# Kernel optimization log

Measured on AMD Instinct MI355X. Metric: run time of the kernel, lower is better.

Reference implementation:

```python
import math
import jax, jax.numpy as jnp
from jax import lax
import numpy as np

D_MODEL = 1024
BATCH = 8
SEQ = 2048
DEPTH = 2

MOBA_HEADS = 8
HEAD_DIM = 64
MOBA_BLOCK = 256
MOBA_TOPK = 3
MOBA_Q_CHUNK = 16
MLA_HEADS = 8
MLA_Q_LORA = 384
MLA_KV_LORA = 256
MLA_NOPE = 64
MLA_ROPE = 32
MLA_V = 64
ROPE_THETA = 10000.0
DIFF_HEADS = 4
DIFF_QK = 64
DIFF_V = 2 * DIFF_QK
PLE_DIM = 256
Q_BLOCK = 128
NORM_EPS = 1e-5
NEG = -1e30

MOBA_W = MOBA_HEADS * HEAD_DIM
MLA_W = MLA_HEADS * MLA_V
DIFF_W = DIFF_HEADS * DIFF_V
DIFF_QK_W = DIFF_HEADS * 2 * DIFF_QK
IN_SIZES = (MOBA_W, MOBA_W, MOBA_W, MOBA_W,
            MLA_Q_LORA, MLA_KV_LORA, MLA_ROPE, MLA_W,
            DIFF_QK_W, DIFF_QK_W, DIFF_W, DIFF_W)
IN_WIDTH = sum(IN_SIZES)
N_BRANCH = 3
ALPHA = (2 * DEPTH) ** 0.25
BETA = (8 * DEPTH) ** -0.25


def _split_points():
    return [int(v) for v in np.cumsum(np.array(IN_SIZES))[:-1]]


def _alibi_slopes():
    n = MOBA_HEADS + DIFF_HEADS
    s = 2.0 ** (-8.0 * (np.arange(n) + 1) / n)
    diff_idx = np.arange(DIFF_HEADS) * (n // DIFF_HEADS)
    moba_idx = np.setdiff1d(np.arange(n), diff_idx)
    return (jnp.asarray(s[moba_idx], dtype=jnp.float32),
            jnp.asarray(s[diff_idx], dtype=jnp.float32))


def _rmsnorm(x, g, eps=1e-6):
    xf = x.astype(jnp.float32)
    y = xf * lax.rsqrt(jnp.mean(xf * xf, axis=-1, keepdims=True) + eps)
    return (y * g.astype(jnp.float32)).astype(x.dtype)


def _layernorm(x, g, b):
    xf = x.astype(jnp.float32)
    mu = jnp.mean(xf, axis=-1, keepdims=True)
    var = jnp.mean(jnp.square(xf - mu), axis=-1, keepdims=True)
    y = (xf - mu) * lax.rsqrt(var + NORM_EPS)
    return (y * g.astype(jnp.float32) + b.astype(jnp.float32)).astype(x.dtype)


def _rope(t, pos):
    d = t.shape[-1]
    freqs = ROPE_THETA ** (-jnp.arange(0, d, 2, dtype=jnp.float32) / d)
    ang = pos.astype(jnp.float32)[:, None] * freqs[None, :]
    cos, sin = jnp.cos(ang), jnp.sin(ang)
    tf = t.astype(jnp.float32)
    t1, t2 = tf[..., : d // 2], tf[..., d // 2:]
    return jnp.concatenate([t1 * cos - t2 * sin, t1 * sin + t2 * cos], axis=-1).astype(t.dtype)


def _split_heads(t, n):
    B, S, _ = t.shape
    return t.reshape(B, S, n, -1).transpose(0, 2, 1, 3)


def _merge_heads(t):
    B, H, S, d = t.shape
    return t.transpose(0, 2, 1, 3).reshape(B, S, H * d)


def moba_attention(q, k, v, slopes):
    B, H, S, dh = q.shape
    blk = MOBA_BLOCK
    nb = -(-S // blk)
    s_pad = nb * blk
    padw = ((0, 0), (0, 0), (0, s_pad - S), (0, 0))
    kp = jnp.pad(k, padw)
    vp = jnp.pad(v, padw)
    kb = kp.reshape(B, H, nb, blk, dh)
    vb = vp.reshape(B, H, nb, blk, dh)
    kmean = jnp.mean(kb.astype(jnp.float32), axis=3)
    pos = jnp.arange(S)
    gate = jnp.einsum('bhsd,bhnd->bhsn', q.astype(jnp.float32), kmean)
    past = jnp.arange(nb)[None, :] < (pos // blk)[:, None]
    gate = jnp.where(past, gate, -jnp.inf)
    kk = min(MOBA_TOPK, nb)
    _, sel = lax.top_k(gate, kk)

    C = MOBA_Q_CHUNK
    nc = S // C
    qc = q.reshape(B, H, nc, C, dh).transpose(2, 0, 1, 3, 4)
    selc = sel.reshape(B, H, nc, C, kk).transpose(2, 0, 1, 3, 4)
    bi = jnp.arange(B)[:, None, None, None]
    hi = jnp.arange(H)[None, :, None, None]
    scale = dh ** -0.5
    offs = jnp.arange(blk)

    def one(args):
        qi, si, c = args
        qpos = c * C + jnp.arange(C)
        ob = (c * C) // blk
        kg = kb[bi, hi, si]
        vg = vb[bi, hi, si]
        s_sel = jnp.einsum('bhqd,bhqjkd->bhqjk', qi, kg).astype(jnp.float32) * scale
        kpos_sel = si[..., None] * blk + offs
        dist_sel = (qpos[None, None, :, None, None] - kpos_sel).astype(jnp.float32)
        s_sel = s_sel - slopes[None, :, None, None, None] * dist_sel
        valid = jnp.arange(kk)[None, :] < (qpos // blk)[:, None]
        s_sel = jnp.where(valid[None, None, :, :, None], s_sel, NEG)
        ko = lax.dynamic_slice_in_dim(kp, ob * blk, blk, axis=2)
        vo = lax.dynamic_slice_in_dim(vp, ob * blk, blk, axis=2)
        dist_own = (qpos[:, None] - (ob * blk + offs)[None, :]).astype(jnp.float32)
        s_own = jnp.einsum('bhqd,bhkd->bhqk', qi, ko).astype(jnp.float32) * scale
        s_own = s_own - slopes[None, :, None, None] * dist_own
        s_own = jnp.where(dist_own >= 0, s_own, NEG)
        s_all = jnp.concatenate([s_sel.reshape(B, H, C, kk * blk), s_own], axis=-1)
        pr = jax.nn.softmax(s_all, axis=-1).astype(v.dtype)
        p_sel = pr[..., : kk * blk].reshape(B, H, C, kk, blk)
        p_own = pr[..., kk * blk:]
        return (jnp.einsum('bhqjk,bhqjkd->bhqd', p_sel, vg)
                + jnp.einsum('bhqk,bhkd->bhqd', p_own, vo))

    out = lax.map(one, (qc, selc, jnp.arange(nc)))
    return out.transpose(1, 2, 0, 3, 4).reshape(B, H, S, dh)


def mla_attention(q, k, v):
    B, H, S, dq = q.shape
    nq = S // Q_BLOCK
    scale = dq ** -0.5
    qb = q.reshape(B, H, nq, Q_BLOCK, dq).transpose(2, 0, 1, 3, 4)
    kpos = jnp.arange(S)

    def one(args):
        qi, i = args
        qpos = i * Q_BLOCK + jnp.arange(Q_BLOCK)
        s = jnp.einsum('bhqd,bhkd->bhqk', qi, k).astype(jnp.float32) * scale
        s = jnp.where(kpos[None, :] <= qpos[:, None], s, NEG)
        pr = jax.nn.softmax(s, axis=-1).astype(v.dtype)
        return jnp.einsum('bhqk,bhkd->bhqd', pr, v)

    out = lax.map(one, (qb, jnp.arange(nq)))
    return out.transpose(1, 2, 0, 3, 4).reshape(B, H, S, -1)


def diff_attention(q, k, v, slopes, lam):
    B, H, S = q.shape[:3]
    nq = S // Q_BLOCK
    scale = DIFF_QK ** -0.5
    qb = q.reshape(B, H, nq, Q_BLOCK, 2, DIFF_QK).transpose(2, 0, 1, 3, 4, 5)
    kpos = jnp.arange(S)

    def one(args):
        qi, i = args
        qpos = i * Q_BLOCK + jnp.arange(Q_BLOCK)
        dist = (qpos[:, None] - kpos[None, :]).astype(jnp.float32)
        s = jnp.einsum('bhqcd,bhkcd->bhcqk', qi, k).astype(jnp.float32) * scale
        s = s - slopes[None, :, None, None, None] * dist
        s = jnp.where(dist >= 0, s, NEG)
        pr = jax.nn.softmax(s, axis=-1)
        a = (pr[:, :, 0] - lam * pr[:, :, 1]).astype(v.dtype)
        return jnp.einsum('bhqk,bhkd->bhqd', a, v)

    out = lax.map(one, (qb, jnp.arange(nq)))
    return out.transpose(1, 2, 0, 3, 4).reshape(B, H, S, -1)


def _layer(x, p_i, li, w_in, gq, gkv, w_uq, w_ukv, lam_p, subln_g, w_a, w_b, w_c,
           w_m, b_m, w_o, ln_g, ln_b, w_pg, w_p, slopes_a, slopes_c):
    B, S, D = x.shape
    pos = jnp.arange(S)
    h = x @ w_in
    (a_q, a_k, a_v, a_z, b_cq, b_ckv, b_kr, b_z,
     c_q, c_k, c_v, c_z) = jnp.split(h, _split_points(), axis=-1)

    ya = moba_attention(_split_heads(a_q, MOBA_HEADS), _split_heads(a_k, MOBA_HEADS),
                        _split_heads(a_v, MOBA_HEADS), slopes_a)
    ya = _merge_heads(ya) * jax.nn.silu(a_z)

    cq = _rmsnorm(b_cq, gq)
    ckv = _rmsnorm(b_ckv, gkv)
    qh = _split_heads(cq @ w_uq, MLA_HEADS)
    q_b = jnp.concatenate([qh[..., :MLA_NOPE], _rope(qh[..., MLA_NOPE:], pos)], axis=-1)
    kvh = _split_heads(ckv @ w_ukv, MLA_HEADS)
    k_rope = _rope(b_kr[:, None], pos)
    k_b = jnp.concatenate([kvh[..., :MLA_NOPE],
                           jnp.broadcast_to(k_rope, (B, MLA_HEADS, S, MLA_ROPE))], axis=-1)
    yb = mla_attention(q_b, k_b, kvh[..., MLA_NOPE:])
    yb = _merge_heads(yb) * jax.nn.silu(b_z)

    lam_init = 0.8 - 0.6 * math.exp(-0.3 * li)
    lf = lam_p.astype(jnp.float32)
    lam = (jnp.exp(jnp.sum(lf[0] * lf[1])) - jnp.exp(jnp.sum(lf[2] * lf[3])) + lam_init)
    qc = c_q.reshape(B, S, DIFF_HEADS, 2, DIFF_QK).transpose(0, 2, 1, 3, 4)
    kc = c_k.reshape(B, S, DIFF_HEADS, 2, DIFF_QK).transpose(0, 2, 1, 3, 4)
    yc = diff_attention(qc, kc, _split_heads(c_v, DIFF_HEADS), slopes_c, lam)
    yc = _rmsnorm(yc, subln_g, eps=1e-5) * (1.0 - lam_init)
    yc = _merge_heads(yc) * jax.nn.silu(c_z)

    g = jax.nn.sigmoid(x @ w_m + b_m)
    ga, gb, gc = jnp.split(g, N_BRANCH, axis=-1)
    merged = ga * (ya @ w_a) + gb * (yb @ w_b) + gc * (yc @ w_c)
    out = merged @ w_o

    r = ALPHA * x + out
    r = r + jax.nn.sigmoid(r @ w_pg) * (p_i @ w_p)
    return _layernorm(r, ln_g, ln_b)


def setup_inputs(seed: int = 0) -> dict:
    key = jax.random.key(seed)
    ks = jax.random.split(key, 20)
    f32 = jnp.float32

    def nrm(k, shape, scale):
        return jax.random.normal(k, shape, f32) * scale

    L, D = DEPTH, D_MODEL
    return {
        'x': nrm(ks[0], (BATCH, SEQ, D), 1.0),
        'p': nrm(ks[1], (L, BATCH, SEQ, PLE_DIM), 1.0),
        'w_in': nrm(ks[2], (L, D, IN_WIDTH), D ** -0.5),
        'mla_q_norm_g': 1.0 + nrm(ks[3], (L, MLA_Q_LORA), 0.01),
        'mla_kv_norm_g': 1.0 + nrm(ks[4], (L, MLA_KV_LORA), 0.01),
        'mla_w_uq': nrm(ks[5], (L, MLA_Q_LORA, MLA_HEADS * (MLA_NOPE + MLA_ROPE)), MLA_Q_LORA ** -0.5),
        'mla_w_ukv': nrm(ks[6], (L, MLA_KV_LORA, MLA_HEADS * (MLA_NOPE + MLA_V)), MLA_KV_LORA ** -0.5),
        'diff_lambda': nrm(ks[7], (L, 4, DIFF_QK), 0.1),
        'diff_subln_g': 1.0 + nrm(ks[8], (L, DIFF_V), 0.01),
        'w_branch_a': nrm(ks[9], (L, MOBA_W, D), BETA * MOBA_W ** -0.5),
        'w_branch_b': nrm(ks[10], (L, MLA_W, D), BETA * MLA_W ** -0.5),
        'w_branch_c': nrm(ks[11], (L, DIFF_W, D), BETA * DIFF_W ** -0.5),
        'w_merge': nrm(ks[12], (L, D, N_BRANCH * D), D ** -0.5),
        'b_merge': nrm(ks[13], (L, N_BRANCH * D), 0.01),
        'w_out': nrm(ks[14], (L, D, D), BETA * D ** -0.5),
        'ln_g': 1.0 + nrm(ks[15], (L, D), 0.01),
        'ln_b': nrm(ks[16], (L, D), 0.01),
        'w_ple_gate': nrm(ks[17], (L, D, D), D ** -0.5),
        'w_ple': nrm(ks[18], (L, PLE_DIM, D), BETA * PLE_DIM ** -0.5),
    }


def reference(x, p, w_in, mla_q_norm_g, mla_kv_norm_g, mla_w_uq, mla_w_ukv, diff_lambda,
              diff_subln_g, w_branch_a, w_branch_b, w_branch_c, w_merge, b_merge, w_out,
              ln_g, ln_b, w_ple_gate, w_ple):
    slopes_a, slopes_c = _alibi_slopes()
    h = x
    for i in range(DEPTH):
        h = _layer(h, p[i], i, w_in[i], mla_q_norm_g[i], mla_kv_norm_g[i], mla_w_uq[i],
                   mla_w_ukv[i], diff_lambda[i], diff_subln_g[i], w_branch_a[i], w_branch_b[i],
                   w_branch_c[i], w_merge[i], b_merge[i], w_out[i], ln_g[i], ln_b[i],
                   w_ple_gate[i], w_ple[i], slopes_a, slopes_c)
    return h
```

## Files before the change

kernel.hip:

```cpp
#include <hip/hip_runtime.h>
#include <hip/hip_cooperative_groups.h>
#include <cstdio>
#include <cstdint>
namespace cg = cooperative_groups;
#ifndef REP_ATT
#define REP_ATT 1
#endif
#ifndef REP_P1
#define REP_P1 1
#endif
#ifndef REP_P0
#define REP_P0 1
#endif

#define LAS __attribute__((address_space(3)))
#define DI __device__ __forceinline__
typedef unsigned short bf16_t;
typedef short bf16x8 __attribute__((ext_vector_type(8)));
typedef short s16x4 __attribute__((ext_vector_type(4)));
typedef float f32x2 __attribute__((ext_vector_type(2)));
typedef float f32x4 __attribute__((ext_vector_type(4)));
typedef float f32x16 __attribute__((ext_vector_type(16)));
typedef unsigned u32x4 __attribute__((ext_vector_type(4)));
typedef unsigned u32x2 __attribute__((ext_vector_type(2)));
// ... 272 lines not shown
#pragma unroll
        for (int ai = 0; ai < 2; ++ai)
#pragma unroll
            for (int m = 0; m < 4; ++m) { bf16_t* rowp = G + (size_t)(row0 + ai * HALF + m * 16) * 3072 + col0;
#pragma unroll
                for (int bj = 0; bj < 2; ++bj) { f32x4 v0 = acc[ai][bj][m][0] + bv[bj][0], v1 = acc[ai][bj][m][1] + bv[bj][1];
#pragma unroll
                    for (int e = 0; e < 4; ++e) { v0[e] = sigm(v0[e]); v1[e] = sigm(v1[e]); }
                    *(u32x4*)(rowp + bj * HALF) = pack8(v0, v1); } }
    }
};
struct EpiMerge {
    const bf16_t* G; bf16_t* MG;
    DI void operator()(const Acc& acc, const Unit& u, int wr, int wc, int fr, int fq) const {
        const int br = u.pn >> 2, pm = u.pm - 64 * br, pn = u.pn & 3;
        const int row0 = pm * BM + wr * 64 + fr, col0 = pn * BM + wc * 32 + 8 * fq;
#pragma unroll
        for (int ai = 0; ai < 2; ++ai)
#pragma unroll
            for (int m = 0; m < 4; ++m) { const size_t row = (size_t)(row0 + ai * HALF + m * 16);
#pragma unroll
                for (int bj = 0; bj < 2; ++bj) { f32x4 g0, g1; unpack8(*(const u32x4*)(G + row * 3072 + br * 1024 + col0 + bj * HALF), g0, g1);
                    f32x4 v0 = acc[ai][bj][m][0] * g0, v1 = acc[ai][bj][m][1] * g1;
                    bf16_t* dst = MG + row * 1024 + col0 + bj * HALF;
                    if (br > 0) { f32x4 p0, p1; unpack8(*(const u32x4*)dst, p0, p1); v0 += p0; v1 += p1; }
                    *(u32x4*)dst = pack8(v0, v1); } }
    }
};
struct EpiR {
    const float* X; float* R; bf16_t* RB;
    DI void operator()(const Acc& acc, const Unit& u, int wr, int wc, int fr, int fq) const {
        const int row0 = u.pm * BM + wr * 64 + fr, col0 = u.pn * BM + wc * 32 + 8 * fq;
#pragma unroll
        for (int ai = 0; ai < 2; ++ai)
#pragma unroll
            for (int m = 0; m < 4; ++m) { const size_t off = (size_t)(row0 + ai * HALF + m * 16) * 1024 + col0;
#pragma unroll
                for (int bj = 0; bj < 2; ++bj) { const f32x4 x0 = *(const f32x4*)(X + off + bj * HALF), x1 = *(const f32x4*)(X + off + bj * HALF + 4);
                    const f32x4 v0 = x0 * ALPHA + acc[ai][bj][m][0], v1 = x1 * ALPHA + acc[ai][bj][m][1];
                    *(f32x4*)(R + off + bj * HALF) = v0; *(f32x4*)(R + off + bj * HALF + 4) = v1;
                    *(u32x4*)(RB + off + bj * HALF) = pack8(v0, v1); } }
    }
};
struct EpiBf {
    bf16_t* O;
    DI void operator()(const Acc& acc, const Unit& u, int wr, int wc, int fr, int fq) const {
        const int row0 = u.pm * BM + wr * 64 + fr, col0 = u.pn * BM + wc * 32 + 8 * fq;
#pragma unroll
        for (int ai = 0; ai < 2; ++ai)
#pragma unroll
            for (int m = 0; m < 4; ++m) { bf16_t* rowp = O + (size_t)(row0 + ai * HALF + m * 16) * 1024 + col0;
#pragma unroll
                for (int bj = 0; bj < 2; ++bj) *(u32x4*)(rowp + bj * HALF) = pack8(acc[ai][bj][m][0], acc[ai][bj][m][1]); }
    }
};
struct EpiR2 {
    float* R; const bf16_t* PP;
    DI void operator()(const Acc& acc, const Unit& u, int wr, int wc, int fr, int fq) const {
        const int row0 = u.pm * BM + wr * 64 + fr, col0 = u.pn * BM + wc * 32 + 8 * fq;
#pragma unroll
        for (int ai = 0; ai < 2; ++ai)
#pragma unroll
            for (int m = 0; m < 4; ++m) { const size_t off = (size_t)(row0 + ai * HALF + m * 16) * 1024 + col0;
#pragma unroll
                for (int bj = 0; bj < 2; ++bj) { f32x4 p0, p1; unpack8(*(const u32x4*)(PP + off + bj * HALF), p0, p1);
                    f32x4 r0 = *(const f32x4*)(R + off + bj * HALF), r1 = *(const f32x4*)(R + off + bj * HALF + 4);
                    const f32x4 a0 = acc[ai][bj][m][0], a1 = acc[ai][bj][m][1];
#pragma unroll
                    for (int e = 0; e < 4; ++e) { r0[e] += sigm(a0[e]) * p0[e]; r1[e] += sigm(a1[e]) * p1[e]; }
                    *(f32x4*)(R + off + bj * HALF) = r0; *(f32x4*)(R + off + bj * HALF + 4) = r1; } }
    }
};
}

DI int crow(int r, int hi) { return (r & 3) + 8 * (r >> 2) + 4 * hi; }
DI s16x4 vtr(LAS const char* p) { typedef short v4i16_t __attribute__((ext_vector_type(4))); return __builtin_bit_cast(s16x4, __builtin_amdgcn_ds_read_tr16_b64_v4i16((LAS v4i16_t*)p)); }
constexpr int AT_SCR = 112 * 1024, AT_KM = 113 * 1024;
constexpr float NEGBIG = -1e30f;
DI float max3f(float a, float b, float c) { return fmaxf(fmaxf(a, b), c); }

template <int DQK, int KW, int DV, int NROWS, bool ALIBI, bool MOBA, bool PIPE, int NSET>
DI void attn_unit(LAS char* lds, const bf16_t* Qp, int ldq, const bf16_t* Kp, int ldk, const bf16_t* Vp, int ldv,
                  const bf16_t* Zp, int ldz, bf16_t* Yp, int ldy, int q0, float sl2, const float* kmp, float lam, const float* subg, float post) {
    constexpr int NTD = NROWS / 64, NS = DQK / 16, ND = DV / 32;
    constexpr int KPITCH = KW * 2 + 16, VPITCH = DV * 2 + 64;
    constexpr int KOFF0 = 0, VOFF0 = 3 * 64 * KPITCH;
    constexpr int KCH = KW / 8, VCH = DV / 8, NKC = 64 * KCH, NVC = 64 * VCH, KPT = (NKC + 511) / 512, VPT = (NVC + 511) / 512;
    static_assert(VOFF0 + 3 * 64 * VPITCH <= AT_SCR, "attention LDS map");
    const int tid = opaque_tid(), lane = tid & 63, r32 = lane & 31, hi = lane >> 5;
    const int wid = __builtin_amdgcn_readfirstlane(tid >> 6);
    const int ro = (NROWS == 256) ? 32 * wid : 32 * (wid & 3);
    const int map = (NROWS == 256) ? 0 : (wid >> 2);
    const int qpos = q0 + ro + r32;
    LAS float* scr = (LAS float*)(lds + AT_SCR) + wid * 32;

    bf16x8 qf[NS];
    { const bf16_t* qrow = Qp + (size_t)qpos * ldq + 64 * map + 8 * hi;
#pragma unroll
      for (int s = 0; s < NS; ++s) qf[s] = *(const bf16x8*)(qrow + 16 * s); }

    unsigned sel = 0xFFu;
    if (MOBA) {
        const int u = q0 >> 8;
        if (u > 3) {
            LAS float* km = (LAS float*)(lds + AT_KM);
            { const int j = tid >> 6, d = tid & 63; if (j < u) km[j * 64 + d] = (kmp[(size_t)(j * 2) * 512 + d] + kmp[(size_t)(j * 2 + 1) * 512 + d]) * (1.f / 256.f); }
            __syncthreads();
            float g[7];
#pragma unroll
            for (int j = 0; j < 7; ++j) { float a = 0.f;
                if (j < u) {
#pragma unroll
                    for (int s = 0; s < 4; ++s) { const f32x4 k0 = *(const LAS f32x4*)(km + j * 64 + 16 * s + 8 * hi), k1 = *(const LAS f32x4*)(km + j * 64 + 16 * s + 8 * hi + 4);
#pragma unroll
                        for (int e = 0; e < 4; ++e) { a += bf2f((bf16_t)qf[s][e]) * k0[e]; a += bf2f((bf16_t)qf[s][4 + e]) * k1[e]; } }
                }
                a += __shfl_xor(a, 32); g[j] = a; }
            sel = 0u;
#pragma unroll
            for (int k = 0; k < 3; ++k) { float best = -INFINITY; int bi = 0;
#pragma unroll
                for (int j = 0; j < 7; ++j) { const bool ok = (j < u) && !((sel >> j) & 1u) && (g[j] > best); best = ok ? g[j] : best; bi = ok ? j : bi; }
                sel |= 1u << bi; }
        }
    }

    f32x16 o[ND];
#pragma unroll
    for (int d0 = 0; d0 < ND; ++d0)
#pragma unroll
        for (int r = 0; r < 16; ++r) o[d0][r] = 0.f;
    f32x16 bias;
#pragma unroll
    for (int r = 0; r < 16; ++r) bias[r] = ALIBI ? sl2 * (float)((r & 3) + 8 * (r >> 2) + 4 * hi) : 0.f;
    const float d32 = ALIBI ? 32.f * sl2 : 0.f;
    float mrun = NEGBIG, lrun = 0.f;
    const int nt = NTD + (q0 >> 6);
    u32x4 kregA[KPT], vregA[VPT], kregB[KPT], vregB[VPT], kregC[KPT], vregC[VPT], kregD[KPT], vregD[VPT];
#define AT_TB(it) ((it) < NTD ? q0 + 64 * (it) : 64 * ((it) - NTD))
#define AT_LOAD(it, kreg, vreg) do { const int _ti = ((it) < nt) ? (it) : nt - 1; const int _kb = AT_TB(_ti); \
        _Pragma("unroll") for (int _i = 0; _i < KPT; ++_i) { const int _c = tid + 512 * _i; if (NKC % 512 == 0 || _i + 1 < KPT || _c < NKC) { const int _r = _c / KCH, _cc = _c % KCH; kreg[_i] = *(const u32x4*)(Kp + (size_t)(_kb + _r) * ldk + 8 * _cc); } } \
        _Pragma("unroll") for (int _i = 0; _i < VPT; ++_i) { const int _c = tid + 512 * _i; if (NVC % 512 == 0 || _i + 1 < VPT || _c < NVC) { const int _r = _c / VCH, _cc = _c % VCH; vreg[_i] = *(const u32x4*)(Vp + (size_t)(_kb + _r) * ldv + 8 * _cc); } } } while (0)
#define AT_STORE(buf, kreg, vreg) do { \
        _Pragma("unroll") for (int _i = 0; _i < KPT; ++_i) { const int _c = tid + 512 * _i; if (NKC % 512 == 0 || _i + 1 < KPT || _c < NKC) { const int _r = _c / KCH, _cc = _c % KCH; *(LAS u32x4*)(lds + KOFF0 + (buf) * 64 * KPITCH + _r * KPITCH + 16 * _cc) = kreg[_i]; } } \
        _Pragma("unroll") for (int _i = 0; _i < VPT; ++_i) { const int _c = tid + 512 * _i; if (NVC % 512 == 0 || _i + 1 < VPT || _c < NVC) { const int _r = _c / VCH, _cc = _c % VCH; *(LAS u32x4*)(lds + VOFF0 + (buf) * 64 * VPITCH + _r * VPITCH + 16 * _cc) = vreg[_i]; } } } while (0)
#define AT_ACTIVE(it) ((it) >= NTD || 64 * (it) <= ro + 31)
#define AT_QK(it, bufi, P0, P1) do { if (AT_ACTIVE(it)) { \
        LAS const char* _Kb = lds + KOFF0 + (bufi) * 64 * KPITCH + r32 * KPITCH + (64 * map + 8 * hi) * 2; \
        _Pragma("unroll") for (int _h = 0; _h < NS; _h += 4) { \
            bf16x8 _kf[8]; \
            _Pragma("unroll") for (int _s = 0; _s < 4; ++_s) if (_h + _s < NS) { _kf[2 * _s] = *(const LAS bf16x8*)(_Kb + 32 * (_h + _s)); _kf[2 * _s + 1] = *(const LAS bf16x8*)(_Kb + 32 * KPITCH + 32 * (_h + _s)); } \
            __builtin_amdgcn_sched_barrier(0); \
            _Pragma("unroll") for (int _s = 0; _s < 4; ++_s) if (_h + _s < NS) { \
                if (_h + _s == 0) { P0 = __builtin_amdgcn_mfma_f32_32x32x16_bf16(_kf[0], qf[0], bias, 0, 0, 0); P1 = __builtin_amdgcn_mfma_f32_32x32x16_bf16(_kf[1], qf[0], bias, 0, 0, 0); } \
                else { P0 = __builtin_amdgcn_mfma_f32_32x32x16_bf16(_kf[2 * _s], qf[_h + _s], P0, 0, 0, 0); P1 = __builtin_amdgcn_mfma_f32_32x32x16_bf16(_kf[2 * _s + 1], qf[_h + _s], P1, 0, 0, 0); } } \
            __builtin_amdgcn_sched_barrier(0); } } } while (0)
    if (NSET == 4) { AT_LOAD(0, kregA, vregA); AT_LOAD(1, kregB, vregB); AT_LOAD(2, kregC, vregC); AT_LOAD(3, kregD, vregD); AT_STORE(0, kregA, vregA); AT_STORE(1, kregB, vregB);
                     AT_LOAD(4, kregA, vregA); AT_LOAD(5, kregB, vregB); }
    else if (NSET == 2) { AT_LOAD(0, kregA, vregA); AT_LOAD(1, kregB, vregB); AT_STORE(0, kregA, vregA); AT_STORE(1, kregB, vregB); AT_LOAD(2, kregA, vregA); AT_LOAD(3, kregB, vregB); }
    else { AT_LOAD(0, kregA, vregA); AT_STORE(0, kregA, vregA); AT_LOAD(1, kregA, vregA); AT_STORE(1, kregA, vregA); AT_LOAD(2, kregA, vregA); }
    __syncthreads();
    const int i16 = lane & 15;
    const int vlane = (4 * hi + (i16 >> 2)) * VPITCH + (16 * ((lane >> 4) & 1) + 4 * (i16 & 3)) * 2;
    f32x16 pa0, pa1, pb0, pb1;
#pragma unroll
    for (int r = 0; r < 16; ++r) { pa0[r] = 0.f; pa1[r] = 0.f; pb0[r] = 0.f; pb1[r] = 0.f; }
    if (PIPE) AT_QK(0, 0, pa0, pa1);
    int bcur = 0;
#define AT_ITER(it, C0, C1, N0, N1, kreg, vreg) do { \
        const int _b1 = (bcur == 2) ? 0 : bcur + 1, _b2 = (_b1 == 2) ? 0 : _b1 + 1; \
        AT_STORE(_b2, kreg, vreg); \
        AT_LOAD((it) + 2 + NSET, kreg, vreg); \
        if (PIPE) { if ((it) + 1 < nt) AT_QK((it) + 1, _b1, N0, N1); } else AT_QK(it, bcur, C0, C1); \
        if (AT_ACTIVE(it)) { \
            const int _kb = AT_TB(it); const bool _diag = (it) < NTD; \
            if (_diag) { const int _kq = _kb + 4 * hi - qpos; \
                _Pragma("unroll") for (int _r = 0; _r < 16; ++_r) { const int _dd = _kq + (_r & 3) + 8 * (_r >> 2); if (_dd > 0) C0[_r] = NEGBIG; if (_dd + 32 > 0) C1[_r] = NEGBIG; } } \
            float _m0 = max3f(C0[0], C0[1], C0[2]), _m1 = max3f(C1[0], C1[1], C1[2]); \
            _Pragma("unroll") for (int _r = 3; _r < 15; _r += 2) { _m0 = max3f(_m0, C0[_r], C0[_r + 1]); _m1 = max3f(_m1, C1[_r], C1[_r + 1]); } \
            _m0 = fmaxf(_m0, C0[15]); _m1 = fmaxf(_m1, C1[15]); \
            const float _c0 = ALIBI ? sl2 * (float)(_kb - qpos) : 0.f; \
            float _mx = fmaxf(_m0, _m1 + d32) + _c0; \
            bool _selok = true; if (MOBA && !_diag) _selok = ((sel >> (_kb >> 8)) & 1u) != 0u; \
            if (!_selok) _mx = NEGBIG; \
            _mx = fmaxf(_mx, __shfl_xor(_mx, 32)); \
            const float _mn = fmaxf(mrun, _mx); \
            if (__any(_mn - mrun > 8.f)) { \
                const float _alpha = __builtin_amdgcn_exp2f(mrun - _mn); lrun *= _alpha; mrun = _mn; \
                scr[r32] = _alpha; \
                asm volatile("s_waitcnt lgkmcnt(0)" ::: "memory"); \
                f32x4 _a4[4]; \
                _Pragma("unroll") for (int _g = 0; _g < 4; ++_g) _a4[_g] = *(const LAS f32x4*)(scr + 8 * _g + 4 * hi); \
                asm volatile("s_waitcnt lgkmcnt(0)" ::: "memory"); \
                _Pragma("unroll") for (int _d0 = 0; _d0 < ND; ++_d0) _Pragma("unroll") for (int _r = 0; _r < 16; ++_r) o[_d0][_r] *= _a4[_r >> 2][_r & 3]; \
            } \
            const float _ms0 = _selok ? (mrun - _c0) : INFINITY, _ms1 = _ms0 - d32; \
            float _ls = 0.f; \
            _Pragma("unroll") for (int _r = 0; _r < 16; ++_r) { C0[_r] = __builtin_amdgcn_exp2f(C0[_r] - _ms0); C1[_r] = __builtin_amdgcn_exp2f(C1[_r] - _ms1); _ls += C0[_r] + C1[_r]; } \
            lrun += _ls; \
            bf16x8 _pa[4]; \
            _Pragma("unroll") for (int _ks = 0; _ks < 2; ++_ks) { u32x4 _w; \
                _w.x = pk2(C0[8 * _ks], C0[8 * _ks + 1]); _w.y = pk2(C0[8 * _ks + 2], C0[8 * _ks + 3]); _w.z = pk2(C0[8 * _ks + 4], C0[8 * _ks + 5]); _w.w = pk2(C0[8 * _ks + 6], C0[8 * _ks + 7]); \
                _pa[_ks] = __builtin_bit_cast(bf16x8, _w); \
                _w.x = pk2(C1[8 * _ks], C1[8 * _ks + 1]); _w.y = pk2(C1[8 * _ks + 2], C1[8 * _ks + 3]); _w.z = pk2(C1[8 * _ks + 4], C1[8 * _ks + 5]); _w.w = pk2(C1[8 * _ks + 6], C1[8 * _ks + 7]); \
                _pa[2 + _ks] = __builtin_bit_cast(bf16x8, _w); } \
            LAS const char* _Vb = lds + VOFF0 + bcur * 64 * VPITCH + vlane; \
            _Pragma("unroll") for (int _d0 = 0; _d0 < ND; ++_d0) { bf16x8 _vf[4]; \
                _Pragma("unroll") for (int _ks = 0; _ks < 4; ++_ks) { \
                    const s16x4 _lo = vtr(_Vb + (16 * _ks) * VPITCH + 64 * _d0), _hh = vtr(_Vb + (16 * _ks + 8) * VPITCH + 64 * _d0); \
                    _vf[_ks] = __builtin_shufflevector(_lo, _hh, 0, 1, 2, 3, 4, 5, 6, 7); } \
                __builtin_amdgcn_sched_barrier(0); \
                _Pragma("unroll") for (int _ks = 0; _ks < 4; ++_ks) o[_d0] = __builtin_amdgcn_mfma_f32_32x32x16_bf16(_pa[_ks], _vf[_ks], o[_d0], 0, 0, 0); \
                __builtin_amdgcn_sched_barrier(0); } \
        } \
        bcur = _b1; \
        asm volatile("s_waitcnt lgkmcnt(0)\n\ts_barrier" ::: "memory"); } while (0)
    if (NSET == 4) {
        for (int it = 0; it < nt; it += 4) {
            AT_ITER(it, pa0, pa1, pb0, pb1, kregC, vregC);
            AT_ITER(it + 1, pb0, pb1, pa0, pa1, kregD, vregD);
            AT_ITER(it + 2, pa0, pa1, pb0, pb1, kregA, vregA);
            AT_ITER(it + 3, pb0, pb1, pa0, pa1, kregB, vregB);
        }
    } else {
        for (int it = 0; it < nt; it += 2) {
            AT_ITER(it, pa0, pa1, pb0, pb1, kregA, vregA);
            if (NSET == 2) AT_ITER(it + 1, pb0, pb1, pa0, pa1, kregB, vregB); else AT_ITER(it + 1, pb0, pb1, pa0, pa1, kregA, vregA);
        }
    }
#undef AT_TB
#undef AT_LOAD
#undef AT_STORE
#undef AT_ACTIVE
#undef AT_QK
#undef AT_ITER
    {
        const float lt = lrun + __shfl_xor(lrun, 32);
        scr[r32] = 1.f / lt;
        asm volatile("s_waitcnt lgkmcnt(0)" ::: "memory");
        f32x4 a4[4];
#pragma unroll
        for (int g = 0; g < 4; ++g) a4[g] = *(const LAS f32x4*)(scr + 8 * g + 4 * hi);
        asm volatile("s_waitcnt lgkmcnt(0)" ::: "memory");
#pragma unroll
        for (int d0 = 0; d0 < ND; ++d0)
#pragma unroll
            for (int r = 0; r < 16; ++r) o[d0][r] *= a4[r >> 2][r & 3];
    }
    if (NROWS == 256) {
#pragma unroll
        for (int d0 = 0; d0 < ND; ++d0)
#pragma unroll
            for (int r = 0; r < 16; ++r) { const size_t row = (size_t)(q0 + ro + crow(r, hi)); const int col = 32 * d0 + r32;
                const float z = bf2f(Zp[row * ldz + col]); Yp[row * ldy + col] = f2bf(o[d0][r] * silu(z)); }
    } else {
        LAS float* xch = (LAS float*)lds;
        if (map == 1) {
#pragma unroll
            for (int d0 = 0; d0 < ND; ++d0)
#pragma unroll
                for (int r = 0; r < 16; ++r) xch[(((wid & 3) * ND + d0) * 16 + r) * 64 + lane] = o[d0][r];
        }
        __syncthreads();
        if (map == 0) {
#pragma unroll
            for (int d0 = 0; d0 < ND; ++d0)
#pragma unroll
                for (int r = 0; r < 16; ++r) o[d0][r] -= lam * xch[(((wid & 3) * ND + d0) * 16 + r) * 64 + lane];
#pragma unroll
            for (int r = 0; r < 16; ++r) { float ss = 0.f;
#pragma unroll
                for (int d0 = 0; d0 < ND; ++d0) ss += o[d0][r] * o[d0][r];
                ss += __shfl_xor(ss, 1); ss += __shfl_xor(ss, 2); ss += __shfl_xor(ss, 4); ss += __shfl_xor(ss, 8); ss += __shfl_xor(ss, 16);
                const float rs = __builtin_amdgcn_rsqf(ss * (1.f / (float)DV) + 1e-5f) * post;
                const size_t row = (size_t)(q0 + ro + crow(r, hi));
#pragma unroll
                for (int d0 = 0; d0 < ND; ++d0) { const int col = 32 * d0 + r32; const float z = bf2f(Zp[row * ldz + col]);
                    Yp[row * ldy + col] = f2bf(o[d0][r] * rs * subg[col] * silu(z)); } }
        }
        __syncthreads();
    }
}

#define XB_TMO      128
#define XB_XCNT(j)  (256  + 64 * (j))
#define XB_XSUB(j)  (1280 + 64 * (j))
#define XB_XGEN(j)  (2304 + 64 * (j))
#define XB_TOP      3328
#define XB_TOPGEN   3392
#define XCD_BAR_WORDS 3456
#define XB_SPIN_CAP (1u << 22)
DI unsigned xb_ld(unsigned* p)              { return __hip_atomic_load(p, __ATOMIC_RELAXED, __HIP_MEMORY_SCOPE_AGENT); }
DI unsigned xb_add(unsigned* p, unsigned v) { return __hip_atomic_fetch_add(p, v, __ATOMIC_RELAXED, __HIP_MEMORY_SCOPE_AGENT); }
DI unsigned xb_xcc_id() { return (unsigned)__builtin_amdgcn_s_getreg((3 << 11) | 20) & 0xFu; }
#define XB_SPIN(cond, bar) do { unsigned _sp = 0; while (cond) { __builtin_amdgcn_s_sleep(1); \
// ... 74 lines not shown
    __syncthreads();
}
typedef const __attribute__((address_space(4))) Params* KParams0;
DI void convert_weights(KParams0 Pk, int l, bf16_t* WT, LAS float* scr) {
    const int tid = opaque_tid();
    constexpr int T0 = 42 * 16, T1 = T0 + 24 * 16, T2 = T1 + 6 * 6, T3 = T2 + 8 * 4, T4 = T3 + 8 * 8, T5 = T4 + 8 * 8, T6 = T5 + 8 * 8, T7 = T6 + 8 * 16, T8 = T7 + 8 * 16, T9 = T8 + 8 * 4;
    for (int t = blockIdx.x; t < T9; t += gridDim.x) {
        const float* src; int srcN, K, kind, loc; bf16_t* dst; const float* ks = nullptr;
        if (t < T0) { src = Pk->in[2] + (size_t)l * 1024 * 5280; srcN = 5280; K = 1024; kind = 0; loc = t; dst = WT + OFF_WIN; }
        else if (t < T1) { src = Pk->in[12] + (size_t)l * 1024 * 3072; srcN = 3072; K = 1024; kind = 1; loc = t - T0; dst = WT + OFF_WIN + (size_t)5376 * 1024; }
        else if (t < T2) { src = Pk->in[5] + (size_t)l * 384 * 768; srcN = 768; K = 384; kind = 2; loc = t - T1; dst = WT + OFF_WUQ; ks = Pk->in[3] + l * 384; }
        else if (t < T3) { src = Pk->in[6] + (size_t)l * 256 * 1024; srcN = 1024; K = 256; kind = 3; loc = t - T2; dst = WT + OFF_WUKV; ks = Pk->in[4] + l * 256; }
        else if (t < T4) { src = Pk->in[9] + (size_t)l * 512 * 1024; srcN = 1024; K = 512; kind = 1; loc = t - T3; dst = WT + OFF_WABC; }
        else if (t < T5) { src = Pk->in[10] + (size_t)l * 512 * 1024; srcN = 1024; K = 512; kind = 1; loc = t - T4; dst = WT + OFF_WABC + (size_t)1024 * 512; }
        else if (t < T6) { src = Pk->in[11] + (size_t)l * 512 * 1024; srcN = 1024; K = 512; kind = 1; loc = t - T5; dst = WT + OFF_WABC + (size_t)2048 * 512; }
        else if (t < T7) { src = Pk->in[14] + (size_t)l * 1024 * 1024; srcN = 1024; K = 1024; kind = 1; loc = t - T6; dst = WT + OFF_WO; }
        else if (t < T8) { src = Pk->in[17] + (size_t)l * 1024 * 1024; srcN = 1024; K = 1024; kind = 1; loc = t - T7; dst = WT + OFF_WPG; }
        else { src = Pk->in[18] + (size_t)l * 256 * 1024; srcN = 1024; K = 256; kind = 1; loc = t - T8; dst = WT + OFF_WP; }
        const int kt = K / 64; const int n0 = (loc / kt) * 128, k0 = (loc % kt) * 64;
        tr_tile(src, srcN, K, dst, kind, n0, k0, ks, scr, tid);
    }
}
DI void convert_rows(const float* src, bf16_t* dst, size_t n) {
    const size_t stride = (size_t)gridDim.x * blockDim.x, ng = n / 8;
    for (size_t i = (size_t)blockIdx.x * blockDim.x + opaque_tid(); i < ng; i += 4 * stride) {
        f32x4 a[4], b[4];
#pragma unroll
        for (int j = 0; j < 4; ++j) { const size_t q = i + j * stride; if (q < ng) { a[j] = *(const f32x4*)(src + q * 8); b[j] = *(const f32x4*)(src + q * 8 + 4); } }
#pragma unroll
        for (int j = 0; j < 4; ++j) { const size_t q = i + j * stride; if (q < ng) *(u32x4*)(dst + q * 8) = pack8(a[j], b[j]); }
    }
}
typedef const __attribute__((address_space(4))) Params* KParams;
DI KParams kparams() { KParams p = (KParams)__builtin_amdgcn_kernarg_segment_ptr(); asm volatile("" : "+s"(p)); return p; }
DI unsigned char* wsbase() { unsigned char* w = kparams()->ws; asm volatile("" : "+s"(w)); return w; }

__global__ void __launch_bounds__(512, 2) fwd_megakernel(Params Punused) {
    extern __shared__ __attribute__((aligned(16))) unsigned char lds_raw[];
    cg::grid_group grid = cg::this_grid();
    LAS unsigned char* lds = (LAS unsigned char*)lds_raw;
#define G opaque_s((int)gridDim.x)
#define cu opaque_s((int)blockIdx.x)
#define XB_  ((bf16_t*)(ws + WS_XB))
#define WT_  ((bf16_t*)(ws + WS_WT))
#define PB_  ((bf16_t*)(ws + WS_PB))
#define Y_   ((bf16_t*)(ws + WS_Y))
#define H_   ((bf16_t*)(ws + WS_H))
#define QB_  ((bf16_t*)(ws + WS_MLA))
#define KB_  (QB_ + (size_t)HM * 768)
#define VB_  (KB_ + (size_t)HM * 768)
#define R_   ((float*)(ws + WS_H))
#define ROPE_ ((float*)(ws + CTL_ROPE))
#define KMP_ ((float*)(ws + CTL_KMP))
#define STQ_ ((float*)(ws + CTL_STQ))
#define STKV_ ((float*)(ws + CTL_STKV))

    if (threadIdx.x < 2) ((volatile LAS unsigned*)(lds + LDS_IDX + 64))[threadIdx.x] = 0u;
    {
        const int tid = opaque_tid();
        KParams P = kparams(); unsigned char* ws = P->ws;
        for (int rep = 0; rep < REP_P0; ++rep) {
        convert_weights(P, 0, WT_, (LAS float*)lds);
        convert_rows(P->in[0], XB_, (size_t)M * D);
        convert_rows(P->in[1], PB_, (size_t)M * 256); }
        float* rope = ROPE_;
        for (int i = cu * 512 + tid; i < SEQ * 16; i += G * 512) {
            const int pos = i >> 4, k = i & 15;
            const float freq = __builtin_amdgcn_exp2f(-(float)k * (13.287712379549449f / 16.f));
            const float ang = (float)pos * freq;
            double rev = (double)ang * 0.15915494309189535; rev -= __builtin_rint(rev);
            const float fr = (float)rev;
            rope[2 * i] = __builtin_amdgcn_cosf(fr); rope[2 * i + 1] = __builtin_amdgcn_sinf(fr);
        }
        if (cu == 0) {
            unsigned* ctl = (unsigned*)(ws + WS_CTL); float* lamv = (float*)(ws + CTL_LAM);
            if (tid < 64) {
#pragma unroll
                for (int l = 0; l < 2; ++l) { const float* dl = P->in[7] + l * 256; float a = dl[tid] * dl[64 + tid], b = dl[128 + tid] * dl[192 + tid];
#pragma unroll
                    for (int s = 1; s < 64; s <<= 1) { a += __shfl_xor(a, s); b += __shfl_xor(b, s); }
                    const float li = (l == 0) ? 0.2f : 0.35550906759096924f;
                    if (tid == 0) lamv[l] = __builtin_amdgcn_exp2f(a * LOG2E) - __builtin_amdgcn_exp2f(b * LOG2E) + li; }
            }
            if (tid < 16) ctl[tid] = 0u;
            if (tid < 128) ((unsigned*)(ws + CTL_DEP))[tid] = 0u;
            { unsigned* bw = (unsigned*)(ws + CTL_BAR); for (int i = tid; i < XCD_BAR_WORDS; i += 512) bw[i] = 0u; }
        }
    }
    grid.sync();
    if (threadIdx.x == 0) { unsigned char* ws = wsbase(); (void)xb_add(&((unsigned*)(ws + CTL_BAR))[XB_XCNT(xb_xcc_id())], 1u); }
#define GSYNC() do { unsigned char* _w = wsbase(); xcd_barrier((unsigned*)(_w + CTL_BAR), (volatile LAS unsigned*)(lds + LDS_IDX + 64)); } while (0)

    for (int l = 0; l < 2; ++l) {
        for (int hf = 0; hf < 2; ++hf) {
            for (int rep = 0; rep < REP_P1; ++rep)
            { unsigned char* ws = wsbase();
              pg8::Gemm g{XB_ + (size_t)hf * HM * D, WT_ + OFF_WIN, D, D}; pg8::P1Order S{G, cu};
              pg8::EpiH E{H_, KB_, KMP_ + (size_t)hf * 32 * 2 * 512, STQ_ + (size_t)hf * HM * 8, STKV_ + (size_t)hf * HM * 4, ROPE_, (unsigned*)(ws + CTL_DEP) + (l * 2 + hf) * 32};
              pg8::gemm_phase(lds, g, S, E); }
            {
                const int Gn = G, rem = 672 % Gn, NE = Gn - rem, e = cu - rem;
                pg8::ListOrder Sq{0, (e >= 0) ? 96 : 0, 3, (e >= 0) ? e : 0, NE}, Skv{96, (e >= 0) ? 224 : 96, 4, (e >= 0) ? e : 0, NE};
                if (opaque_tid() == 0) {
                    unsigned char* ws = wsbase(); unsigned* dep = (unsigned*)(ws + CTL_DEP) + (l * 2 + hf) * 32; pg8::Unit u;
                    for (int pass = 0; pass < 2; ++pass)
                        for (int i = 0; pass == 0 ? Sq.next(i, u) : Skv.next(i, u); ++i) {
                            unsigned sp = 0;
                            while (__hip_atomic_load(dep + u.pm, __ATOMIC_RELAXED, __HIP_MEMORY_SCOPE_AGENT) < 24u) { __builtin_amdgcn_s_sleep(2); if (++sp > (1u << 24)) break; }
                        }
                    __builtin_amdgcn_fence(__ATOMIC_ACQUIRE, "agent");
                    asm volatile("s_waitcnt vmcnt(0)" ::: "memory");
                }
                __syncthreads();
                { unsigned char* ws = wsbase();
                  pg8::Gemm g{H_ + C_CQL, WT_ + OFF_WUQ, HP, 384};
                  pg8::EpiUp<0> E{QB_, KB_, VB_, STQ_ + (size_t)hf * HM * 8, ROPE_}; pg8::gemm_phase(lds, g, Sq, E); }
                { unsigned char* ws = wsbase();
                  pg8::Gemm g{H_ + C_CKV, WT_ + OFF_WUKV, HP, 256};
                  pg8::EpiUp<1> E{QB_, KB_, VB_, STKV_ + (size_t)hf * HM * 4, ROPE_}; pg8::gemm_phase(lds, g, Skv, E); }
            }
            GSYNC();
            {
                for (int rep = 0; rep < REP_ATT; ++rep)
                for (int vcu = cu; vcu < 256; vcu += G)
                for (int step = 0; step < 4; ++step) {
                    KParams P = kparams(); unsigned char* ws = P->ws;
                    const int x = vcu & 7, sl_ = vcu >> 3;
                    int type, u, bh;
                    if (sl_ < 16) { if (step >= 3) break;
                        if (step < 2) { type = 2; bh = 2 * x + (sl_ >> 3); const int j = sl_ & 7; u = (step == 0) ? 15 - j : j; }
                        else { type = 1; bh = 4 * x + (sl_ >> 2); u = sl_ & 3; } }
                    else { if (step >= 3) break; const int t = sl_ - 16, j = t & 3; bh = 4 * x + (t >> 2);
                        type = (step < 2) ? 0 : 1; u = (step == 1) ? j : 7 - j; }
                    if (type == 0) {
                        const int bl = bh >> 3, h = bh & 7, bg = 4 * hf + bl; const size_t ho = (size_t)bh * SEQ * 64;
                        const float sl = __builtin_amdgcn_exp2f(-(2.f / 3.f) * (float)(h + (h >> 1) + 2)) * LOG2E;
                        attn_unit<64, 64, 64, 256, true, true, true, 4>((LAS char*)lds, H_ + HM_AQ + ho, 64, H_ + HM_AK + ho, 64, H_ + HM_AV + ho, 64,
                            H_ + (size_t)bl * SEQ * HP + C_AZ + h * 64, HP,
                            Y_ + (size_t)bg * SEQ * 512 + h * 64, 512, u * 256, sl, KMP_ + (size_t)bg * 8 * 2 * 512 + h * 64, 0.f, nullptr, 1.f);
                    } else if (type == 1) {
                        const int bl = bh >> 3, h = bh & 7, bg = 4 * hf + bl;
                        attn_unit<96, 96, 64, 256, false, false, true, 2>((LAS char*)lds, QB_ + (size_t)bh * SEQ * 96, 96, KB_ + (size_t)bh * SEQ * 96, 96,
                            VB_ + (size_t)bh * SEQ * 64, 64, H_ + (size_t)bl * SEQ * HP + C_BZ + h * 64, HP,
                            Y_ + (size_t)M * 512 + (size_t)bg * SEQ * 512 + h * 64, 512, u * 256, 0.f, nullptr, 0.f, nullptr, 1.f);
                    } else {
                        const int bl = bh >> 2, h = bh & 3, bg = 4 * hf + bl; const size_t ho = (size_t)bh * SEQ * 128;
                        const float sl = __builtin_amdgcn_exp2f(-(2.f / 3.f) * (float)(3 * h + 1)) * LOG2E;
                        const float lam = ((const float*)(ws + CTL_LAM))[l];
                        const float post = (l == 0) ? 0.8f : (1.f - 0.35550906759096924f);
                        attn_unit<64, 128, 128, 128, true, false, false, 1>((LAS char*)lds, H_ + HM_CQ + ho, 128, H_ + HM_CK + ho, 128, H_ + HM_CV + ho, 128,
                            H_ + (size_t)bl * SEQ * HP + C_CZ + h * 128, HP,
                            Y_ + (size_t)2 * M * 512 + (size_t)bg * SEQ * 512 + h * 128, 512, u * 128, sl, nullptr, lam, P->in[8] + l * 128, post);
                    }
                }
            }
            GSYNC();
        }
        { KParams P = kparams(); unsigned char* ws = P->ws;
          pg8::Gemm g{XB_, WT_ + OFF_WIN + (size_t)5376 * 1024, D, D}; pg8::StaticOrder S; S.init(M, 3072, G, cu);
          pg8::EpiG E{H_, P->in[13] + l * 3072}; pg8::gemm_phase(lds, g, S, E); }
        GSYNC();
        { unsigned char* ws = wsbase();
          pg8::Gemm g{Y_, WT_ + OFF_WABC, 512, 512}; pg8::MergeOrder S{cu, G};
          pg8::EpiMerge E{H_, XB_}; pg8::gemm_phase(lds, g, S, E); }
        GSYNC();
        { KParams P = kparams(); unsigned char* ws = P->ws;
          pg8::Gemm g{XB_, WT_ + OFF_WO, D, D}; pg8::StaticOrder S; S.init(M, D, G, cu);
          pg8::EpiR E{(l == 0) ? P->in[0] : (const float*)P->out, R_, Y_}; pg8::gemm_phase(lds, g, S, E); }
        GSYNC();
        { unsigned char* ws = wsbase();
          pg8::Gemm g{PB_, WT_ + OFF_WP, 256, 256}; pg8::StaticOrder S; S.init(M, D, G, cu);
          pg8::EpiBf E{XB_}; pg8::gemm_phase(lds, g, S, E); }
        { unsigned char* ws = wsbase();
          pg8::Gemm g{Y_, WT_ + OFF_WPG, D, D}; pg8::StaticOrder S; S.init(M, D, G, cu);
          pg8::EpiR2 E{R_, XB_}; pg8::gemm_phase(lds, g, S, E); }
        GSYNC();
        {
            KParams P = kparams(); unsigned char* ws = P->ws;
            const int tid = opaque_tid(), lane = tid & 63, wid = tid >> 6;
            const float* lg = P->in[15] + l * 1024; const float* lb = P->in[16] + l * 1024;
            float* outp = P->out; const float* R = R_; bf16_t* XB = XB_;
            const int gstep = (int)gridDim.x * 8;
            for (int row = (int)blockIdx.x * 8 + wid; row < M; row += 2 * gstep) {
                const bool two = row + gstep < M;
                const float* rp0 = R + (size_t)row * 1024; const float* rp1 = R + (size_t)(two ? row + gstep : row) * 1024;
                f32x4 v[2][4]; float s0 = 0.f, s1 = 0.f;
#pragma unroll
                for (int j = 0; j < 4; ++j) { v[0][j] = *(const f32x4*)(rp0 + 4 * lane + 256 * j); v[1][j] = *(const f32x4*)(rp1 + 4 * lane + 256 * j); }
#pragma unroll
                for (int j = 0; j < 4; ++j) { s0 += (v[0][j][0] + v[0][j][1]) + (v[0][j][2] + v[0][j][3]); s1 += (v[1][j][0] + v[1][j][1]) + (v[1][j][2] + v[1][j][3]); }
#pragma unroll
                for (int k = 1; k < 64; k <<= 1) { s0 += __shfl_xor(s0, k); s1 += __shfl_xor(s1, k); }
                const float mu0 = s0 * (1.f / 1024.f), mu1 = s1 * (1.f / 1024.f); float q0 = 0.f, q1 = 0.f;
#pragma unroll
                for (int j = 0; j < 4; ++j) { v[0][j] -= mu0; v[1][j] -= mu1;
                    q0 += (v[0][j][0] * v[0][j][0] + v[0][j][1] * v[0][j][1]) + (v[0][j][2] * v[0][j][2] + v[0][j][3] * v[0][j][3]);
                    q1 += (v[1][j][0] * v[1][j][0] + v[1][j][1] * v[1][j][1]) + (v[1][j][2] * v[1][j][2] + v[1][j][3] * v[1][j][3]); }
#pragma unroll
                for (int k = 1; k < 64; k <<= 1) { q0 += __shfl_xor(q0, k); q1 += __shfl_xor(q1, k); }
                const float rs0 = __builtin_amdgcn_rsqf(q0 * (1.f / 1024.f) + 1e-5f), rs1 = __builtin_amdgcn_rsqf(q1 * (1.f / 1024.f) + 1e-5f);
#pragma unroll
                for (int j = 0; j < 4; ++j) { const f32x4 gv = *(const f32x4*)(lg + 4 * lane + 256 * j), bv = *(const f32x4*)(lb + 4 * lane + 256 * j);
#pragma unroll
                    for (int t = 0; t < 2; ++t) { if (t == 1 && !two) break;
                        const size_t rr = (size_t)(t == 0 ? row : row + gstep);
                        const f32x4 y = v[t][j] * (t == 0 ? rs0 : rs1) * gv + bv;
                        *(f32x4*)(outp + rr * 1024 + 4 * lane + 256 * j) = y;
                        if (l == 0) { u32x2 w; w.x = pk2(y[0], y[1]); w.y = pk2(y[2], y[3]); *(u32x2*)(XB + rr * 1024 + 4 * lane + 256 * j) = w; } } }
            }
            if (l == 0) {
                __syncthreads();
                convert_weights(P, 1, WT_, (LAS float*)lds);
                convert_rows(P->in[1] + (size_t)M * 256, PB_, (size_t)M * 256);
            }
        }
        if (l == 0) GSYNC();
    }
}

#undef G
// ... 22 lines not shown
```

Measured before the change: 1.802 ms.

## Schedule short attention tiles via atomic work queue and interleave PV MFMAs

```diff
diff --git a/kernel.hip b/kernel.hip
--- a/kernel.hip
+++ b/kernel.hip
@@ -378,7 +378,7 @@
 template <int DQK, int KW, int DV, int NROWS, bool ALIBI, bool MOBA, bool PIPE, int NSET>
 DI void attn_unit(LAS char* lds, const bf16_t* Qp, int ldq, const bf16_t* Kp, int ldk, const bf16_t* Vp, int ldv,
                   const bf16_t* Zp, int ldz, bf16_t* Yp, int ldy, int q0, float sl2, const float* kmp, float lam, const float* subg, float post) {
-    constexpr int NTD = NROWS / 64, NS = DQK / 16, ND = DV / 32;
+    constexpr int NTD = NROWS / 64, NS = DQK / 16, ND = DV / 32, PVG = (DV == 64) ? 2 : 1;
     constexpr int KPITCH = KW * 2 + 16, VPITCH = DV * 2 + 64;
     constexpr int KOFF0 = 0, VOFF0 = 3 * 64 * KPITCH;
     constexpr int KCH = KW / 8, VCH = DV / 8, NKC = 64 * KCH, NVC = 64 * VCH, KPT = (NKC + 511) / 512, VPT = (NVC + 511) / 512;
@@ -501,12 +501,13 @@
                 _w.x = pk2(C1[8 * _ks], C1[8 * _ks + 1]); _w.y = pk2(C1[8 * _ks + 2], C1[8 * _ks + 3]); _w.z = pk2(C1[8 * _ks + 4], C1[8 * _ks + 5]); _w.w = pk2(C1[8 * _ks + 6], C1[8 * _ks + 7]); \
                 _pa[2 + _ks] = __builtin_bit_cast(bf16x8, _w); } \
             LAS const char* _Vb = lds + VOFF0 + bcur * 64 * VPITCH + vlane; \
-            _Pragma("unroll") for (int _d0 = 0; _d0 < ND; ++_d0) { bf16x8 _vf[4]; \
-                _Pragma("unroll") for (int _ks = 0; _ks < 4; ++_ks) { \
-                    const s16x4 _lo = vtr(_Vb + (16 * _ks) * VPITCH + 64 * _d0), _hh = vtr(_Vb + (16 * _ks + 8) * VPITCH + 64 * _d0); \
-                    _vf[_ks] = __builtin_shufflevector(_lo, _hh, 0, 1, 2, 3, 4, 5, 6, 7); } \
+            _Pragma("unroll") for (int _d0 = 0; _d0 < ND; _d0 += PVG) { bf16x8 _vf[4 * PVG];        \
+                _Pragma("unroll") for (int _e = 0; _e < PVG; ++_e) _Pragma("unroll") for (int _ks = 0; _ks < 4; ++_ks) { \
+                    const s16x4 _lo = vtr(_Vb + (16 * _ks) * VPITCH + 64 * (_d0 + _e)), _hh = vtr(_Vb + (16 * _ks + 8) * VPITCH + 64 * (_d0 + _e)); \
+                    _vf[4 * _e + _ks] = __builtin_shufflevector(_lo, _hh, 0, 1, 2, 3, 4, 5, 6, 7); } \
                 __builtin_amdgcn_sched_barrier(0); \
-                _Pragma("unroll") for (int _ks = 0; _ks < 4; ++_ks) o[_d0] = __builtin_amdgcn_mfma_f32_32x32x16_bf16(_pa[_ks], _vf[_ks], o[_d0], 0, 0, 0); \
+                _Pragma("unroll") for (int _ks = 0; _ks < 4; ++_ks) _Pragma("unroll") for (int _e = 0; _e < PVG; ++_e) \
+                    o[_d0 + _e] = __builtin_amdgcn_mfma_f32_32x32x16_bf16(_pa[_ks], _vf[4 * _e + _ks], o[_d0 + _e], 0, 0, 0); \
                 __builtin_amdgcn_sched_barrier(0); } \
         } \
         bcur = _b1; \
@@ -747,7 +748,7 @@
                     const float li = (l == 0) ? 0.2f : 0.35550906759096924f;
                     if (tid == 0) lamv[l] = __builtin_amdgcn_exp2f(a * LOG2E) - __builtin_amdgcn_exp2f(b * LOG2E) + li; }
             }
-            if (tid < 16) ctl[tid] = 0u;
+            if (tid < 64) ctl[tid] = 0u;
             if (tid < 128) ((unsigned*)(ws + CTL_DEP))[tid] = 0u;
             { unsigned* bw = (unsigned*)(ws + CTL_BAR); for (int i = tid; i < XCD_BAR_WORDS; i += 512) bw[i] = 0u; }
         }
@@ -786,21 +787,26 @@
             }
             GSYNC();
             {
-                for (int rep = 0; rep < REP_ATT; ++rep)
                 for (int vcu = cu; vcu < 256; vcu += G)
-                for (int step = 0; step < 4; ++step) {
+                for (int step = 0; ; ++step) {
                     KParams P = kparams(); unsigned char* ws = P->ws;
                     const int x = vcu & 7, sl_ = vcu >> 3;
                     int type, u, bh;
-                    if (sl_ < 16) { if (step >= 3) break;
-                        if (step < 2) { type = 2; bh = 2 * x + (sl_ >> 3); const int j = sl_ & 7; u = (step == 0) ? 15 - j : j; }
-                        else { type = 1; bh = 4 * x + (sl_ >> 2); u = sl_ & 3; } }
-                    else { if (step >= 3) break; const int t = sl_ - 16, j = t & 3; bh = 4 * x + (t >> 2);
-                        type = (step < 2) ? 0 : 1; u = (step == 1) ? j : 7 - j; }
+                    if (step < 2) {
+                        if (sl_ < 16) { type = 2; bh = 2 * x + (sl_ >> 3); const int j = sl_ & 7; u = (step == 0) ? 15 - j : j; }
+                        else { const int t = sl_ - 16; bh = 4 * x + (t >> 2); type = step; u = 7 - (t & 3); }
+                    } else {
+                        if (opaque_tid() == 0) *(LAS int*)(lds + LDS_IDX) = (int)atomicAdd((unsigned*)(ws + WS_CTL) + 16 + (l * 2 + hf) * 8 + x, 1u);
+                        __syncthreads();
+                        const int k = *(LAS int*)(lds + LDS_IDX);
+                        __syncthreads();
+                        if (k >= 32) break;
+                        u = 3 - (k >> 3); type = (k & 4) ? 0 : 1; bh = 4 * x + (k & 3);
+                    }
                     if (type == 0) {
                         const int bl = bh >> 3, h = bh & 7, bg = 4 * hf + bl; const size_t ho = (size_t)bh * SEQ * 64;
                         const float sl = __builtin_amdgcn_exp2f(-(2.f / 3.f) * (float)(h + (h >> 1) + 2)) * LOG2E;
-                        attn_unit<64, 64, 64, 256, true, true, true, 4>((LAS char*)lds, H_ + HM_AQ + ho, 64, H_ + HM_AK + ho, 64, H_ + HM_AV + ho, 64,
+                        attn_unit<64, 64, 64, 256, true, true, true, 2>((LAS char*)lds, H_ + HM_AQ + ho, 64, H_ + HM_AK + ho, 64, H_ + HM_AV + ho, 64,
                             H_ + (size_t)bl * SEQ * HP + C_AZ + h * 64, HP,
                             Y_ + (size_t)bg * SEQ * 512 + h * 64, 512, u * 256, sl, KMP_ + (size_t)bg * 8 * 2 * 512 + h * 64, 0.f, nullptr, 1.f);
                     } else if (type == 1) {
```

After: 1.788 ms. Within noise of the previous version (-0.8%).
